# Performance work log

Hardware: AMD Instinct MI355X
Metric: run time of the kernel (lower is better)

The kernel has to match this reference:

```python
"""Hybrid streaming-encoder trunk: DEPTH layers of a macaron block whose middle sub-layer runs three
chunk-causal token mixers in parallel (Griffin-style gated merge), followed by a final RMSNorm.

Per layer:
  x = x + 0.5 * SwiGLU_1(RMSNorm(x))
  h = RMSNorm(x)
  [conv | retention | attention] columns = h @ W_in          (one combined input projection)
  y_A = B * causal_depthwise_conv3(C * u)                     (short gated convolution, 512 ch)
  y_B = silu(g) * HeadNorm(chunkwise retention(q, k, v))      (4 heads, multi-scale decay, rotary q/k)
  y_C = banded chunk attention + clipped relative bias        (8 heads, own chunk + 8 previous chunks)
  m   = sum_i sigmoid(h @ Wg_i) * (y_i @ Wb_i)                 (per-channel gated merge, D_MODEL wide)
  x = x + m @ W_out                                           (one output projection)
  x = x + 0.5 * SwiGLU_2(RMSNorm(x))
out = RMSNorm_final(x)

Input  x: (BATCH, SEQ, D_MODEL) float32.  Output: (BATCH, SEQ, D_MODEL).
"""
import jax, jax.numpy as jnp
from jax import lax

D_MODEL = 1024
BATCH = 8
SEQ = 8192
DEPTH = 2

CHUNK = 64
D_FF = 2816
BRANCH_W = 512
N_BRANCH = 3
CONV_W = 3
H_RET = 4
DK_RET = BRANCH_W // H_RET
DV_RET = BRANCH_W // H_RET
H_ATT = 8
DH_ATT = BRANCH_W // H_ATT
N_PREV_CHUNKS = 8
BAND = (N_PREV_CHUNKS + 1) * CHUNK
REL_CLIP = 128
N_REL = 2 * REL_CLIP + 1
IN_COLS = 3 * BRANCH_W + 4 * BRANCH_W + 3 * BRANCH_W
EPS = 1e-6
NEG_INF = -1e30
ROPE_BASE = 10000.0


def _rmsnorm(x, w):
    xf = x.astype(jnp.float32)
    xf = xf * lax.rsqrt(jnp.mean(xf * xf, axis=-1, keepdims=True) + EPS)
    return (xf * w.astype(jnp.float32)).astype(x.dtype)


def _swiglu(h, w_gate, w_up, w_down):
    return (jax.nn.silu(h @ w_gate) * (h @ w_up)) @ w_down


def _short_gated_conv(u, b_gate, c_gate, conv_w):
    z = c_gate * u
    zp = jnp.pad(z, ((0, 0), (CONV_W - 1, 0), (0, 0)))
    s = z.shape[1]
    conv = sum(conv_w[j] * zp[:, j:j + s] for j in range(CONV_W))
    return b_gate * conv


def _rotary(x, cos, sin):
    half = x.shape[-1] // 2
    x1, x2 = x[..., :half], x[..., half:]
    c = cos[None, :, None, :]
    s_ = sin[None, :, None, :]
    return jnp.concatenate([x1 * c - x2 * s_, x1 * s_ + x2 * c], axis=-1).astype(x.dtype)


def _retention(q, k, v, g):
    """Chunkwise-recurrent retention, chunk-causal (decay gamma^|n-m| inside a chunk).
    q,k: (B,S,H_RET,DK_RET) rotated; v: (B,S,H_RET,DV_RET); g: (B,S,BRANCH_W). Returns (B,S,BRANCH_W)."""
    bsz, s = q.shape[:2]
    nc = s // CHUNK
    log_gamma = jnp.log1p(-jnp.exp2(-5.0 - jnp.arange(H_RET, dtype=jnp.float32)))
    pos = jnp.arange(CHUNK, dtype=jnp.float32)
    d_intra = jnp.exp(log_gamma[:, None, None] * jnp.abs(pos[:, None] - pos[None, :]))
    q_decay = jnp.exp(log_gamma[:, None] * (pos + 1.0))
    k_decay = jnp.exp(log_gamma[:, None] * (CHUNK - 1.0 - pos))
    chunk_decay = jnp.exp(log_gamma * CHUNK)

    def to_chunks(t):
        return t.astype(jnp.float32).reshape(bsz, nc, CHUNK, H_RET, -1).transpose(1, 0, 3, 2, 4)

    qc = to_chunks(q) * (DK_RET ** -0.5)
    kc, vc = to_chunks(k), to_chunks(v)

    def step(state, qkv):
        qb, kb, vb = qkv
        inner = jnp.einsum('bhnk,bhmk->bhnm', qb, kb) * d_intra[None]
        o = jnp.einsum('bhnm,bhmv->bhnv', inner, vb) \
            + jnp.einsum('bhnk,bhkv->bhnv', qb * q_decay[None, :, :, None], state)
        state = state * chunk_decay[None, :, None, None] \
            + jnp.einsum('bhmk,bhmv->bhkv', kb * k_decay[None, :, :, None], vb)
        return state, o

    s0 = jnp.zeros((bsz, H_RET, DK_RET, DV_RET), jnp.float32)
    _, o = lax.scan(step, s0, (qc, kc, vc))
    o = o.transpose(1, 0, 3, 2, 4).reshape(bsz, s, H_RET, DV_RET)
    o = o * lax.rsqrt(jnp.mean(o * o, axis=-1, keepdims=True) + EPS)
    o = o.reshape(bsz, s, BRANCH_W).astype(g.dtype)
    return jax.nn.silu(g) * o


def _chunk_band_attention(q, k, v, rel_bias):
    """Each query chunk attends to its own chunk and the previous N_PREV_CHUNKS chunks.
    q,k,v: (B,S,H_ATT,DH_ATT); rel_bias: (H_ATT, N_REL). Returns (B,S,BRANCH_W)."""
    bsz, s = q.shape[:2]
    nc = s // CHUNK
    pad = N_PREV_CHUNKS * CHUNK
    qc = q.reshape(bsz, nc, CHUNK, H_ATT, DH_ATT).transpose(1, 0, 3, 2, 4)
    kp = jnp.pad(k, ((0, 0), (pad, 0), (0, 0), (0, 0))).transpose(0, 2, 1, 3)
    vp = jnp.pad(v, ((0, 0), (pad, 0), (0, 0), (0, 0))).transpose(0, 2, 1, 3)
    n = jnp.arange(CHUNK)
    m = jnp.arange(BAND)
    dist = (pad + n)[:, None] - m[None, :]
    idx = jnp.clip(dist, -REL_CLIP, REL_CLIP) + REL_CLIP
    bias = rel_bias[:, idx].astype(jnp.float32)
    scale = DH_ATT ** -0.5

    def one_chunk(args):
        c, q_blk = args
        kb = lax.dynamic_slice_in_dim(kp, c * CHUNK, BAND, axis=2)
        vb = lax.dynamic_slice_in_dim(vp, c * CHUNK, BAND, axis=2)
        sc = jnp.einsum('bhnd,bhmd->bhnm', q_blk, kb).astype(jnp.float32) * scale + bias[None]
        valid = m >= (N_PREV_CHUNKS - c) * CHUNK
        sc = jnp.where(valid[None, None, None, :], sc, NEG_INF)
        p = jax.nn.softmax(sc, axis=-1).astype(vb.dtype)
        return jnp.einsum('bhnm,bhmd->bhnd', p, vb)

    out = lax.map(one_chunk, (jnp.arange(nc), qc))
    return out.transpose(1, 0, 3, 2, 4).reshape(bsz, s, BRANCH_W)


def setup_inputs(seed: int = 0) -> dict:
    key = jax.random.key(seed)
    ks = jax.random.split(key, 20)
    f32 = jnp.float32

    def w(k, shape, fan_in):
        return jax.random.normal(k, shape, f32) * (fan_in ** -0.5)

    def gain(k, shape):
        return 1.0 + 0.05 * jax.random.normal(k, shape, f32)

    return {
        "x": jax.random.normal(ks[0], (BATCH, SEQ, D_MODEL), f32),
        "ffn1_norm": gain(ks[1], (DEPTH, D_MODEL)),
        "ffn1_w_gate": w(ks[2], (DEPTH, D_MODEL, D_FF), D_MODEL),
        "ffn1_w_up": w(ks[3], (DEPTH, D_MODEL, D_FF), D_MODEL),
        "ffn1_w_down": w(ks[4], (DEPTH, D_FF, D_MODEL), D_FF),
        "mix_norm": gain(ks[5], (DEPTH, D_MODEL)),
        "w_in": w(ks[6], (DEPTH, D_MODEL, IN_COLS), D_MODEL),
        "conv_w": w(ks[7], (DEPTH, CONV_W, BRANCH_W), CONV_W),
        "rel_bias": 0.5 * jax.random.normal(ks[8], (DEPTH, H_ATT, N_REL), f32),
        "w_branch": w(ks[9], (DEPTH, N_BRANCH, BRANCH_W, D_MODEL), BRANCH_W),
        "w_merge_gate": w(ks[10], (DEPTH, N_BRANCH, D_MODEL, D_MODEL), D_MODEL),
        "w_out": w(ks[11], (DEPTH, D_MODEL, D_MODEL), D_MODEL),
        "ffn2_norm": gain(ks[12], (DEPTH, D_MODEL)),
        "ffn2_w_gate": w(ks[13], (DEPTH, D_MODEL, D_FF), D_MODEL),
        "ffn2_w_up": w(ks[14], (DEPTH, D_MODEL, D_FF), D_MODEL),
        "ffn2_w_down": w(ks[15], (DEPTH, D_FF, D_MODEL), D_FF),
        "final_norm": gain(ks[16], (D_MODEL,)),
    }


def reference(x, ffn1_norm, ffn1_w_gate, ffn1_w_up, ffn1_w_down, mix_norm, w_in, conv_w,
              rel_bias, w_branch, w_merge_gate, w_out, ffn2_norm, ffn2_w_gate, ffn2_w_up,
              ffn2_w_down, final_norm):
    bsz, s, _ = x.shape
    inv_freq = ROPE_BASE ** (-jnp.linspace(0.0, 1.0, DK_RET // 2, dtype=jnp.float32))
    ang = jnp.arange(s, dtype=jnp.float32)[:, None] * inv_freq[None, :]
    cos, sin = jnp.cos(ang), jnp.sin(ang)
    split_pts = [BRANCH_W * i for i in range(1, IN_COLS // BRANCH_W)]

    for l in range(DEPTH):
        x = x + 0.5 * _swiglu(_rmsnorm(x, ffn1_norm[l]), ffn1_w_gate[l], ffn1_w_up[l], ffn1_w_down[l])

        h = _rmsnorm(x, mix_norm[l])
        cols = jnp.split(h @ w_in[l], split_pts, axis=-1)
        cu, cb, cc, rq, rk, rv, rg, aq, ak, av = cols

        y_conv = _short_gated_conv(cu, cb, cc, conv_w[l])

        rq = _rotary(rq.reshape(bsz, s, H_RET, DK_RET), cos, sin)
        rk = _rotary(rk.reshape(bsz, s, H_RET, DK_RET), cos, sin)
        y_ret = _retention(rq, rk, rv.reshape(bsz, s, H_RET, DV_RET), rg)

        y_att = _chunk_band_attention(aq.reshape(bsz, s, H_ATT, DH_ATT),
                                      ak.reshape(bsz, s, H_ATT, DH_ATT),
                                      av.reshape(bsz, s, H_ATT, DH_ATT), rel_bias[l])

        merged = sum(jax.nn.sigmoid(h @ w_merge_gate[l, i]) * (y @ w_branch[l, i])
                     for i, y in enumerate((y_conv, y_ret, y_att)))
        x = x + merged @ w_out[l]

        x = x + 0.5 * _swiglu(_rmsnorm(x, ffn2_norm[l]), ffn2_w_gate[l], ffn2_w_up[l], ffn2_w_down[l])

    return _rmsnorm(x, final_norm)
```

## Files before the change

### kernel.hip

```cpp
#include <hip/hip_runtime.h>
#include <hip/hip_cooperative_groups.h>
#include <cstdio>
#include <cstdint>
#include <cmath>
namespace cg = cooperative_groups;

#ifndef MK_MULTI
#define MK_MULTI 0
#endif

#ifndef PROBE
#define PROBE 0
#endif
#ifndef PH_MASK
#define PH_MASK 0x1ff
#endif
#define HAS(x) (((PH_MASK) >> (x)) & 1)
#define DI __device__ __forceinline__
#define LAS __attribute__((address_space(3)))
typedef unsigned short bf16_t;
typedef short bf16x8 __attribute__((ext_vector_type(8)));
typedef float f32x4 __attribute__((ext_vector_type(4)));
typedef float f32x16 __attribute__((ext_vector_type(16)));
typedef unsigned u32x4 __attribute__((ext_vector_type(4)));
// ... 234 lines not shown
#pragma unroll
            for (int m = 0; m < 4; ++m) {
                const int rl = u.pm * BM + ai * HALF + wr * 64 + m * 16 + fr; const float rs = __shfl(ai ? rs1 : rs0, m * 16 + fr);
                if (pn >= 20) {
#pragma unroll
                    for (int bj = 0; bj < 2; ++bj) { const f32x4 a0 = acc[ai][bj][m][0] * rs, a1 = acc[ai][bj][m][1] * rs;
                        u32x4 w; w.x = pk2(sigm(a0[0]), sigm(a0[1])); w.y = pk2(sigm(a0[2]), sigm(a0[3])); w.z = pk2(sigm(a1[0]), sigm(a1[1])); w.w = pk2(sigm(a1[2]), sigm(a1[3]));
                        *(u32x4*)(G + (size_t)rl * GZ + (pn - 20) * BM + bj * HALF + wc * 32 + 8 * fq) = w; }
                } else if (pn >= 6 && pn < 10) {
                    const int pos = (row0 + rl) & (SEQ - 1), hh = wc >> 1, dd0 = 32 * (wc & 1) + 8 * fq;
                    const f32x4 c0 = *(const f32x4*)(cosT + pos * 64 + dd0), c1 = *(const f32x4*)(cosT + pos * 64 + dd0 + 4);
                    const f32x4 s0 = *(const f32x4*)(sinT + pos * 64 + dd0), s1 = *(const f32x4*)(sinT + pos * 64 + dd0 + 4);
                    const f32x4 x10 = acc[ai][0][m][0] * rs, x11 = acc[ai][0][m][1] * rs, x20 = acc[ai][1][m][0] * rs, x21 = acc[ai][1][m][1] * rs;
                    const f32x4 y10 = x10 * c0 - x20 * s0, y11 = x11 * c1 - x21 * s1, y20 = x10 * s0 + x20 * c0, y21 = x11 * s1 + x21 * c1;
                    u32x4 w1, w2; w1.x = pk2(y10[0], y10[1]); w1.y = pk2(y10[2], y10[3]); w1.z = pk2(y11[0], y11[1]); w1.w = pk2(y11[2], y11[3]);
                    w2.x = pk2(y20[0], y20[1]); w2.y = pk2(y20[2], y20[3]); w2.z = pk2(y21[0], y21[1]); w2.w = pk2(y21[2], y21[3]);
                    bf16_t* p = cols + (size_t)rl * INC + pn * BM + hh * 128 + dd0;
                    *(u32x4*)p = w1; *(u32x4*)(p + 64) = w2;
                } else {
#pragma unroll
                    for (int bj = 0; bj < 2; ++bj) { const f32x4 a0 = acc[ai][bj][m][0] * rs, a1 = acc[ai][bj][m][1] * rs;
                        u32x4 w; w.x = pk2(a0[0], a0[1]); w.y = pk2(a0[2], a0[3]); w.z = pk2(a1[0], a1[1]); w.w = pk2(a1[2], a1[3]);
                        *(u32x4*)(cols + (size_t)rl * INC + pn * BM + bj * HALF + wc * 32 + 8 * fq) = w; }
                }
            }
    }
};
struct EpiBranch {
    const bf16_t* Gt; bf16_t* Mb; int dry;
    DI void operator()(const f32x4 (&acc)[2][2][4][2], const Unit& u, int wr, int wc, int fr, int fq) const {
        const int br = u.pn >> 2, pc = u.pn & 3;
#pragma unroll
        for (int ai = 0; ai < 2; ++ai) {
            u32x4 gv[4][2], mv[4][2];
#pragma unroll
            for (int m = 0; m < 4; ++m)
#pragma unroll
                for (int bj = 0; bj < 2; ++bj) { const int rl = u.pm * BM + ai * HALF + wr * 64 + m * 16 + fr;
                    gv[m][bj] = *(const u32x4*)(Gt + (size_t)rl * GZ + u.pn * BM + bj * HALF + wc * 32 + 8 * fq);
                    if (br) mv[m][bj] = *(const u32x4*)(Mb + (size_t)rl * DM + pc * BM + bj * HALF + wc * 32 + 8 * fq); else mv[m][bj] = (u32x4){0u, 0u, 0u, 0u}; }
            asm volatile("" ::: "memory");
#pragma unroll
            for (int m = 0; m < 4; ++m)
#pragma unroll
                for (int bj = 0; bj < 2; ++bj) {
                    const int rl = u.pm * BM + ai * HALF + wr * 64 + m * 16 + fr; const u32x4 g = gv[m][bj], mm = mv[m][bj];
                    const f32x4 a0 = acc[ai][bj][m][0], a1 = acc[ai][bj][m][1];
                    u32x4 w; w.x = pk2(bflo(mm.x) + bflo(g.x) * a0[0], bfhi(mm.x) + bfhi(g.x) * a0[1]); w.y = pk2(bflo(mm.y) + bflo(g.y) * a0[2], bfhi(mm.y) + bfhi(g.y) * a0[3]);
                    w.z = pk2(bflo(mm.z) + bflo(g.z) * a1[0], bfhi(mm.z) + bfhi(g.z) * a1[1]); w.w = pk2(bflo(mm.w) + bflo(g.w) * a1[2], bfhi(mm.w) + bfhi(g.w) * a1[3]);
                    if (!dry) *(u32x4*)(Mb + (size_t)rl * DM + pc * BM + bj * HALF + wc * 32 + 8 * fq) = w;
                }
            asm volatile("" ::: "memory");
        }
    }
};
}

struct Params { const float* in[17]; float* out; unsigned char* ws; int lo, hi; float invf[64]; };
enum { I_X = 0, I_F1N, I_F1G, I_F1U, I_F1D, I_MN, I_WIN, I_CW, I_RB, I_WB, I_WMG, I_WO, I_F2N, I_F2G, I_F2U, I_F2D, I_FN };

struct WJob { const float* src; int ld, K, N; const float* gain; bf16_t* dst; int Kdst, koff, mode, rowoff; };
DI WJob get_job(const Params& P, int l, int j) {
    WJob w; unsigned char* wl = P.ws + WS_WT + (size_t)l * WLAYER;
    w.gain = nullptr; w.koff = 0; w.mode = 0; w.rowoff = 0;
    if (j == 0 || j == 1 || j == 11 || j == 12) {
        const bool second = j >= 11; const bool up = (j == 1 || j == 12);
        w.src = P.in[second ? (up ? I_F2U : I_F2G) : (up ? I_F1U : I_F1G)] + (size_t)l * DM * DFF; w.ld = DFF; w.K = DM; w.N = DFF;
        w.gain = P.in[second ? I_F2N : I_F1N] + l * DM; w.dst = (bf16_t*)(wl + (second ? WO6 : WO1)); w.Kdst = DM; w.mode = 1; w.rowoff = up ? 128 : 0;
    } else if (j == 2 || j == 13) {
        w.src = P.in[j == 2 ? I_F1D : I_F2D] + (size_t)l * DFF * DM; w.ld = DM; w.K = DFF; w.N = DM; w.dst = (bf16_t*)(wl + (j == 2 ? WO2 : WO7)); w.Kdst = DFF;
    } else if (j == 3) {
        w.src = P.in[I_WIN] + (size_t)l * DM * INC; w.ld = INC; w.K = DM; w.N = INC; w.gain = P.in[I_MN] + l * DM; w.dst = (bf16_t*)(wl + WO3); w.Kdst = DM; w.mode = 2;
    } else if (j >= 4 && j <= 6) {
        const int i = j - 4; w.src = P.in[I_WMG] + (size_t)(l * 3 + i) * DM * DM; w.ld = DM; w.K = DM; w.N = DM; w.gain = P.in[I_MN] + l * DM; w.dst = (bf16_t*)(wl + WO3); w.Kdst = DM; w.rowoff = INC + i * DM;
    } else if (j >= 7 && j <= 9) {
        const int i = j - 7; w.src = P.in[I_WB] + (size_t)(l * 3 + i) * 512 * DM; w.ld = DM; w.K = 512; w.N = DM; w.dst = (bf16_t*)(wl + WO4); w.Kdst = 512; w.rowoff = i * DM;
    } else {
        w.src = P.in[I_WO] + (size_t)l * DM * DM; w.ld = DM; w.K = DM; w.N = DM; w.dst = (bf16_t*)(wl + WO5); w.Kdst = DM;
    }
    return w;
}
DI void wt_tile(const WJob& w, int tile, LAS float* scr, int tid) {
    const int nbn = w.N / 64, kb = tile / nbn, nb = tile % nbn, k0 = kb * 64, n0 = nb * 64;
    float scale = 1.f;
    if (w.mode == 2) { if (n0 >= 1536 && n0 < 2048) scale = 0.08838834764831845f; else if (n0 >= 3584 && n0 < 4096) scale = 0.125f * LOG2E; }
#pragma unroll
    for (int i = 0; i < 8; ++i) { const int kk = i * 8 + (tid >> 6), nn = tid & 63;
        float v = w.src[(size_t)(k0 + kk) * w.ld + n0 + nn] * scale; if (w.gain) v *= w.gain[k0 + kk];
        scr[kk * 65 + nn] = v; }
    __syncthreads();
    { const int n = tid >> 3, kc = tid & 7, ng = n0 + n; int row;
      if (w.mode == 1) row = (ng >> 7) * 256 + w.rowoff + (ng & 127);
      else if (w.mode == 2 && ng >= 1536 && ng < 2560) { const int pnn = ng >> 8, cl = ng & 255, hh = cl >> 7, d = cl & 127; row = pnn * 256 + (d < 64 ? hh * 64 + d : 128 + hh * 64 + (d - 64)); }
      else row = w.rowoff + ng;
      const LAS float* s = scr + (8 * kc) * 65 + n;
      u32x4 o; o.x = pk2(s[0], s[65]); o.y = pk2(s[2 * 65], s[3 * 65]); o.z = pk2(s[4 * 65], s[5 * 65]); o.w = pk2(s[6 * 65], s[7 * 65]);
      *(u32x4*)(w.dst + (size_t)row * w.Kdst + w.koff + k0 + 8 * kc) = o; }
    __syncthreads();
}
DI float wave_sum(float v) {
#pragma unroll
    for (int o = 1; o < 64; o <<= 1) v += __shfl_xor(v, o);
    return v;
}
DI void prologue(const Params& P, LAS unsigned char* lds) {
    const int tid = otid(), lane = tid & 63, wid = tid >> 6, G = gridDim.x;
    LAS float* scr = (LAS float*)lds;
    for (int l = 0; l < 2; ++l)
        for (int j = 0; j < 14; ++j) { const WJob w = get_job(P, l, j); const int ntile = (w.K / 64) * (w.N / 64);
            for (int t = obid(); t < ntile; t += G) wt_tile(w, t, scr, tid); }
    if (blockIdx.x == 0) { unsigned* bw = (unsigned*)(P.ws + WS_BAR); for (int i = tid; i < XCD_BAR_WORDS; i += 512) bw[i] = 0u; }
    const float* x = P.in[I_X]; bf16_t* xb = (bf16_t*)(P.ws + WS_XB); float* ssq = (float*)(P.ws + WS_SSQ);
    for (int row = obid() * 8 + wid; row < MTOK; row += G * 8) {
        const f32x4* xr = (const f32x4*)(x + (size_t)row * DM) + lane; float s = 0.f;
        u32x2* o8 = (u32x2*)(xb + (size_t)row * DM) + lane;
#pragma unroll
        for (int j = 0; j < 4; ++j) { const f32x4 v = xr[64 * j]; s += (v.x * v.x + v.y * v.y) + (v.z * v.z + v.w * v.w); u32x2 o; o.x = pk2(v.x, v.y); o.y = pk2(v.z, v.w); o8[64 * j] = o; }
        s = wave_sum(s);
        if (lane < 16) ssq[(size_t)row * 16 + lane] = lane == 0 ? s : 0.f;
    }
    float* cosT = (float*)(P.ws + WS_COS); float* sinT = (float*)(P.ws + WS_SIN);
    for (int idx = obid() * 512 + tid; idx < SEQ * 64; idx += G * 512) {
        const int pos = idx >> 6, i = idx & 63;
        const float ang = (float)pos * P.invf[i];
        const double rev = (double)ang * 0.15915494309189535; const float fr = (float)(rev - floor(rev));
        cosT[idx] = __builtin_amdgcn_cosf(fr); sinT[idx] = __builtin_amdgcn_sinf(fr);
    }
}

DI void conv_phase(const Params& P, int l, int dry = 0) {
    bf16_t* cols = (bf16_t*)(P.ws + WS_COLS); const float* cw = P.in[I_CW] + l * 3 * 512;
    const int gt = obid() * 512 + otid(), stride = gridDim.x * 512;
    for (int it = gt; it < (HROWS / 8) * 64; it += stride) {
        const int cg8 = it & 63, t0 = (it >> 6) * 8, ch = cg8 * 8;
        float w0[8], w1[8], w2[8], z1[8], z2[8];
#pragma unroll
        for (int e = 0; e < 8; ++e) { w0[e] = cw[ch + e]; w1[e] = cw[512 + ch + e]; w2[e] = cw[1024 + ch + e]; z1[e] = 0.f; z2[e] = 0.f; }
        if ((t0 & (SEQ - 1)) != 0) {
            const u32x4 u1 = *(const u32x4*)(cols + (size_t)(t0 - 1) * INC + ch), c1 = *(const u32x4*)(cols + (size_t)(t0 - 1) * INC + 1024 + ch);
            const u32x4 u2 = *(const u32x4*)(cols + (size_t)(t0 - 2) * INC + ch), c2 = *(const u32x4*)(cols + (size_t)(t0 - 2) * INC + 1024 + ch);
#pragma unroll
            for (int e = 0; e < 4; ++e) { z1[2 * e] = bflo(u1[e]) * bflo(c1[e]); z1[2 * e + 1] = bfhi(u1[e]) * bfhi(c1[e]); z2[2 * e] = bflo(u2[e]) * bflo(c2[e]); z2[2 * e + 1] = bfhi(u2[e]) * bfhi(c2[e]); }
        }
#pragma unroll
        for (int e4 = 0; e4 < 8; e4 += 4) {
            u32x4 uu[4], bb[4], cc[4];
#pragma unroll
            for (int q = 0; q < 4; ++q) { const bf16_t* rp = cols + (size_t)(t0 + e4 + q) * INC + ch; uu[q] = *(const u32x4*)rp; bb[q] = *(const u32x4*)(rp + 512); cc[q] = *(const u32x4*)(rp + 1024); }
            asm volatile("" ::: "memory");
#pragma unroll
            for (int q = 0; q < 4; ++q) {
                float y[8];
#pragma unroll
                for (int e = 0; e < 4; ++e) {
                    const float za = bflo(uu[q][e]) * bflo(cc[q][e]), zb = bfhi(uu[q][e]) * bfhi(cc[q][e]);
                    y[2 * e] = bflo(bb[q][e]) * (w0[2 * e] * z2[2 * e] + w1[2 * e] * z1[2 * e] + w2[2 * e] * za);
                    y[2 * e + 1] = bfhi(bb[q][e]) * (w0[2 * e + 1] * z2[2 * e + 1] + w1[2 * e + 1] * z1[2 * e + 1] + w2[2 * e + 1] * zb);
                    z2[2 * e] = z1[2 * e]; z2[2 * e + 1] = z1[2 * e + 1]; z1[2 * e] = za; z1[2 * e + 1] = zb;
                }
                u32x4 o; o.x = pk2(y[0], y[1]); o.y = pk2(y[2], y[3]); o.z = pk2(y[4], y[5]); o.w = pk2(y[6], y[7]);
                if (!dry) *(u32x4*)(cols + (size_t)(t0 + e4 + q) * INC + 512 + ch) = o;
            }
            asm volatile("" ::: "memory");
        }
    }
}

constexpr int RS = 136;
DI float ret_lg(int hh) { return log2f(1.0f - exp2f(-5.0f - (float)hh)); }
DI void ret_local_unit(const Params& P, LAS unsigned char* lds, int unit) {
    const int tid = otid(), wid = tid >> 6, lane = tid & 63, r = lane & 31, h = lane >> 5;
    const int bl = unit >> 6, hh = (unit >> 4) & 3, seg = unit & 15, rowbase = bl * SEQ + seg * 512;
    const bf16_t* cols = (const bf16_t*)(P.ws + WS_COLS); float* T = (float*)(P.ws + WS_T) + (size_t)unit * 16384;
    LAS bf16_t* Ks = (LAS bf16_t*)lds; LAS bf16_t* Vs = Ks + 64 * RS;
    const float lg = ret_lg(hh);
    const int a = wid >> 1, b0 = (wid & 1) * 2, tg = (lane >> 4) & 1, tq = (lane & 15) >> 2, tp = lane & 3;
    f32x16 acc[2];
#pragma unroll
    for (int i = 0; i < 16; ++i) { acc[0][i] = 0.f; acc[1][i] = 0.f; }
    for (int c = 0; c < 8; ++c) {
        __syncthreads();
#pragma unroll
        for (int e = 0; e < 2; ++e) { const int idx = tid + 512 * e, row = idx >> 4, sg = idx & 15;
            const bf16_t* gp = cols + (size_t)(rowbase + c * 64 + row) * INC + hh * 128 + sg * 8;
            const u32x4 kv = *(const u32x4*)(gp + 2048), vv = *(const u32x4*)(gp + 2560);
            const float sc = exp2f(lg * (float)(511 - (c * 64 + row)));
            u32x4 ks; ks.x = pk2(bflo(kv.x) * sc, bfhi(kv.x) * sc); ks.y = pk2(bflo(kv.y) * sc, bfhi(kv.y) * sc); ks.z = pk2(bflo(kv.z) * sc, bfhi(kv.z) * sc); ks.w = pk2(bflo(kv.w) * sc, bfhi(kv.w) * sc);
            *(LAS u32x4*)(Ks + row * RS + sg * 8) = ks; *(LAS u32x4*)(Vs + row * RS + sg * 8) = vv; }
        __syncthreads();
#pragma unroll
        for (int s = 0; s < 4; ++s) {
            const int tr0 = (16 * s + 8 * h + tq) * RS + 16 * tg + 4 * tp;
            const bf16x8 af = cat8(trd(Ks + tr0 + 32 * a), trd(Ks + tr0 + 4 * RS + 32 * a));
            const bf16x8 bf0 = cat8(trd(Vs + tr0 + 32 * b0), trd(Vs + tr0 + 4 * RS + 32 * b0)), bf1 = cat8(trd(Vs + tr0 + 32 * (b0 + 1)), trd(Vs + tr0 + 4 * RS + 32 * (b0 + 1)));
            acc[0] = MFMA32(af, bf0, acc[0]); acc[1] = MFMA32(af, bf1, acc[1]);
        }
    }
#pragma unroll
    for (int bb = 0; bb < 2; ++bb)
#pragma unroll
        for (int i = 0; i < 16; ++i) T[(size_t)(32 * a + crow(i, h)) * 128 + 32 * (b0 + bb) + r] = acc[bb][i];
}
DI void ret_scan_unit(const Params& P, LAS unsigned char* lds, int unit, int dry = 0) {
    const int tid = otid(), wid = tid >> 6, lane = tid & 63, r = lane & 31, h = lane >> 5;
    const int bl = unit >> 6, hh = (unit >> 4) & 3, seg = unit & 15, rowbase = bl * SEQ + seg * 512;
    bf16_t* cols = (bf16_t*)(P.ws + WS_COLS); const float* T = (const float*)(P.ws + WS_T);
    LAS bf16_t* Qs = (LAS bf16_t*)lds; LAS bf16_t* Ks = Qs + 64 * RS; LAS bf16_t* Kd = Ks + 64 * RS; LAS bf16_t* Vs = Kd + 64 * RS; LAS bf16_t* St = Vs + 64 * RS;
    LAS float* red = (LAS float*)(St + 128 * RS);
    const float lg = ret_lg(hh);
    const int a = wid >> 1, b0 = (wid & 1) * 2, nt = wid >> 2, vt = wid & 3, tg = (lane >> 4) & 1, tq = (lane & 15) >> 2, tp = lane & 3;
    f32x16 Sacc[2];
#pragma unroll
    for (int i = 0; i < 16; ++i) { Sacc[0][i] = 0.f; Sacc[1][i] = 0.f; }
    for (int p = 0; p < seg; ++p) {
        const float f = exp2f(lg * 512.0f * (float)(seg - 1 - p)); const float* Tp = T + (size_t)(unit - seg + p) * 16384;
#pragma unroll
        for (int bb = 0; bb < 2; ++bb)
#pragma unroll
            for (int i = 0; i < 16; ++i) Sacc[bb][i] += f * Tp[(size_t)(32 * a + crow(i, h)) * 128 + 32 * (b0 + bb) + r];
    }
    const float g64 = exp2f(lg * 64.0f);
    u32x4 pq[2], pk[2], pv[2];
#pragma unroll
    for (int e = 0; e < 2; ++e) { const int idx = tid + 512 * e, row = idx >> 4, sg = idx & 15; const bf16_t* gp = cols + (size_t)(rowbase + row) * INC + hh * 128 + sg * 8;
        pq[e] = *(const u32x4*)(gp + 1536); pk[e] = *(const u32x4*)(gp + 2048); pv[e] = *(const u32x4*)(gp + 2560); }
    __syncthreads();
    for (int c = 0; c < 8; ++c) {
#pragma unroll
        for (int bb = 0; bb < 2; ++bb)
#pragma unroll
            for (int g4 = 0; g4 < 4; ++g4) { u32x2 w; w.x = pk2(Sacc[bb][4 * g4], Sacc[bb][4 * g4 + 1]); w.y = pk2(Sacc[bb][4 * g4 + 2], Sacc[bb][4 * g4 + 3]);
                *(LAS u32x2*)(St + (32 * (b0 + bb) + r) * RS + 32 * a + 8 * g4 + 4 * h) = w; }
#pragma unroll
        for (int e = 0; e < 2; ++e) { const int idx = tid + 512 * e, row = idx >> 4, sg = idx & 15;
            const u32x4 qv = pq[e], kv = pk[e], vv = pv[e];
            const float sc = ex2(lg * (float)(63 - row));
            u32x4 ks; ks.x = pk2(bflo(kv.x) * sc, bfhi(kv.x) * sc); ks.y = pk2(bflo(kv.y) * sc, bfhi(kv.y) * sc); ks.z = pk2(bflo(kv.z) * sc, bfhi(kv.z) * sc); ks.w = pk2(bflo(kv.w) * sc, bfhi(kv.w) * sc);
            *(LAS u32x4*)(Qs + row * RS + sg * 8) = qv; *(LAS u32x4*)(Ks + row * RS + sg * 8) = kv; *(LAS u32x4*)(Kd + row * RS + sg * 8) = ks; *(LAS u32x4*)(Vs + row * RS + sg * 8) = vv; }
        __syncthreads();
        if (c + 1 < 8) {
#pragma unroll
            for (int e = 0; e < 2; ++e) { const int idx = tid + 512 * e, row = idx >> 4, sg = idx & 15; const bf16_t* gp = cols + (size_t)(rowbase + (c + 1) * 64 + row) * INC + hh * 128 + sg * 8;
                pq[e] = *(const u32x4*)(gp + 1536); pk[e] = *(const u32x4*)(gp + 2048); pv[e] = *(const u32x4*)(gp + 2560); }
        }
        f32x16 pT[2];
#pragma unroll
        for (int i = 0; i < 16; ++i) { pT[0][i] = 0.f; pT[1][i] = 0.f; }
#pragma unroll
        for (int ks = 0; ks < 8; ++ks) {
            const bf16x8 qf = *(const LAS bf16x8*)(Qs + (32 * nt + r) * RS + 16 * ks + 8 * h);
            const bf16x8 k0 = *(const LAS bf16x8*)(Ks + r * RS + 16 * ks + 8 * h), k1 = *(const LAS bf16x8*)(Ks + (32 + r) * RS + 16 * ks + 8 * h);
            pT[0] = MFMA32(k0, qf, pT[0]); pT[1] = MFMA32(k1, qf, pT[1]);
        }
        const int nq = 32 * nt + r;
#pragma unroll
        for (int mt = 0; mt < 2; ++mt)
#pragma unroll
            for (int i = 0; i < 16; ++i) { const int mm = 32 * mt + crow(i, h); const int dd = nq > mm ? nq - mm : mm - nq; pT[mt][i] *= ex2(lg * (float)dd); }
        f32x16 O1, O2;
#pragma unroll
        for (int i = 0; i < 16; ++i) { O1[i] = 0.f; O2[i] = 0.f; }
#pragma unroll
        for (int mt = 0; mt < 2; ++mt)
#pragma unroll
            for (int s = 0; s < 2; ++s) {
                const bf16x8 af = pack8(pT[mt][8 * s], pT[mt][8 * s + 1], pT[mt][8 * s + 2], pT[mt][8 * s + 3], pT[mt][8 * s + 4], pT[mt][8 * s + 5], pT[mt][8 * s + 6], pT[mt][8 * s + 7]);
                const int tr0 = (32 * mt + 16 * s + 4 * h + tq) * RS + 32 * vt + 16 * tg + 4 * tp;
                const bf16x8 bf = cat8(trd(Vs + tr0), trd(Vs + tr0 + 8 * RS));
                O1 = MFMA32(af, bf, O1);
            }
#pragma unroll
        for (int ks = 0; ks < 8; ++ks) {
            const bf16x8 qf = *(const LAS bf16x8*)(Qs + (32 * nt + r) * RS + 16 * ks + 8 * h);
            const bf16x8 sf = *(const LAS bf16x8*)(St + (32 * vt + r) * RS + 16 * ks + 8 * h);
            O2 = MFMA32(qf, sf, O2);
        }
#pragma unroll
        for (int i = 0; i < 16; ++i) { const int n = 32 * nt + crow(i, h); O1[i] += ex2(lg * (float)(n + 1)) * O2[i]; }
#pragma unroll
        for (int i = 0; i < 16; ++i) { float v = O1[i] * O1[i];
            v += __shfl_xor(v, 1); v += __shfl_xor(v, 2); v += __shfl_xor(v, 4); v += __shfl_xor(v, 8); v += __shfl_xor(v, 16);
            if (r == 0) red[(32 * nt + crow(i, h)) * 4 + vt] = v; }
#pragma unroll
        for (int i = 0; i < 16; ++i) { Sacc[0][i] *= g64; Sacc[1][i] *= g64; }
#pragma unroll
        for (int s = 0; s < 4; ++s) {
            const int tr0 = (16 * s + 8 * h + tq) * RS + 16 * tg + 4 * tp;
            const bf16x8 af = cat8(trd(Kd + tr0 + 32 * a), trd(Kd + tr0 + 4 * RS + 32 * a));
            const bf16x8 bf0 = cat8(trd(Vs + tr0 + 32 * b0), trd(Vs + tr0 + 4 * RS + 32 * b0)), bf1 = cat8(trd(Vs + tr0 + 32 * (b0 + 1)), trd(Vs + tr0 + 4 * RS + 32 * (b0 + 1)));
            Sacc[0] = MFMA32(af, bf0, Sacc[0]); Sacc[1] = MFMA32(af, bf1, Sacc[1]);
        }
        __syncthreads();
#pragma unroll
        for (int i = 0; i < 16; ++i) { const int n = 32 * nt + crow(i, h); const f32x4 q = *(const LAS f32x4*)(red + n * 4);
            const float rn = __builtin_amdgcn_rsqf(((q.x + q.y) + (q.z + q.w)) * (1.f / 128.f) + EPS);
            bf16_t* gp = cols + (size_t)(rowbase + c * 64 + n) * INC + 3072 + hh * 128 + 32 * vt + r;
            const float gv = bf2f(*gp); const bf16_t yv = f2bf(gv * sigm(gv) * O1[i] * rn); if (!dry) *gp = yv; }
        __syncthreads();
    }
}

constexpr int VS = 72;
constexpr int ATT_BIAS_OFF = 0, ATT_SCR_OFF = 8704, ATT_V_OFF = 10240;
DI void attn_scores(f32x16 (&sT)[2], const bf16_t* kbase, const bf16x8 (&qf)[4], int r, int h) {
#pragma unroll
    for (int i = 0; i < 16; ++i) { sT[0][i] = 0.f; sT[1][i] = 0.f; }
    bf16x8 kf[2][4];
#pragma unroll
    for (int t = 0; t < 2; ++t)
#pragma unroll
        for (int d0 = 0; d0 < 4; ++d0) kf[t][d0] = *(const bf16x8*)(kbase + (size_t)(32 * t + r) * INC + 16 * d0 + 8 * h);
#pragma unroll
    for (int d0 = 0; d0 < 4; ++d0) { sT[0] = MFMA32(kf[0][d0], qf[d0], sT[0]); sT[1] = MFMA32(kf[1][d0], qf[d0], sT[1]); }
}
DI void attn_bias(f32x16 (&sT)[2], const LAS float* bt, int j, int n, int h) {
    if (j <= 5) { const float b = bt[256];
#pragma unroll
        for (int i = 0; i < 16; ++i) { sT[0][i] += b; sT[1][i] += b; }
    } else {
#pragma unroll
        for (int t = 0; t < 2; ++t)
#pragma unroll
            for (int i = 0; i < 16; ++i) { const int mm = 32 * t + crow(i, h); int dist = 64 * (8 - j) + n - mm; dist = dist > 128 ? 128 : dist; sT[t][i] += bt[dist + 128]; }
    }
}
DI void attn_unit(bf16_t* cols, LAS unsigned char* lds, int wid, int lane, int bl, int hh, int c, int qh, int dry) {
    const int r = lane & 31, h = lane >> 5;
    const LAS float* bt = (const LAS float*)(lds + ATT_BIAS_OFF) + hh * 264;
    LAS float* scr = (LAS float*)(lds + ATT_SCR_OFF) + wid * 32;
    LAS bf16_t* Vs = (LAS bf16_t*)(lds + ATT_V_OFF + wid * (64 * VS * 2));
    const int seqbase = bl * SEQ, tq0 = seqbase + c * 64 + 32 * qh, n = 32 * qh + r;
    bf16x8 qf[4];
#pragma unroll
    for (int d0 = 0; d0 < 4; ++d0) qf[d0] = *(const bf16x8*)(cols + (size_t)(tq0 + r) * INC + 3584 + hh * 64 + 16 * d0 + 8 * h);
    const int j0 = c >= 8 ? 0 : 8 - c;
    float mx = -1e30f;
    for (int j = j0; j <= 8; ++j) {
        f32x16 sT[2]; attn_scores(sT, cols + (size_t)(seqbase + (c - 8 + j) * 64) * INC + 4096 + hh * 64, qf, r, h); attn_bias(sT, bt, j, n, h);
#pragma unroll
        for (int i = 0; i < 16; ++i) mx = fmaxf(mx, fmaxf(sT[0][i], sT[1][i]));
    }
    mx = fmaxf(mx, __shfl_xor(mx, 32));
    f32x16 O[2]; float lsum = 0.f;
#pragma unroll
    for (int i = 0; i < 16; ++i) { O[0][i] = 0.f; O[1][i] = 0.f; }
    for (int j = j0; j <= 8; ++j) {
        const size_t tk0 = (size_t)(seqbase + (c - 8 + j) * 64);
#pragma unroll
        for (int e = 0; e < 8; ++e) { const int idx = e * 64 + lane, row = idx >> 3, sg = idx & 7;
            const u32x4 v = *(const u32x4*)(cols + (tk0 + row) * INC + 4608 + hh * 64 + sg * 8); *(LAS u32x4*)(Vs + row * VS + sg * 8) = v; }
        f32x16 sT[2]; attn_scores(sT, cols + tk0 * INC + 4096 + hh * 64, qf, r, h); attn_bias(sT, bt, j, n, h);
#pragma unroll
        for (int t = 0; t < 2; ++t)
#pragma unroll
            for (int i = 0; i < 16; ++i) { const float p = ex2(sT[t][i] - mx); sT[t][i] = p; lsum += p; }
        asm volatile("s_waitcnt lgkmcnt(0)" ::: "memory");
#pragma unroll
        for (int t = 0; t < 2; ++t)
#pragma unroll
            for (int s = 0; s < 2; ++s) {
                const bf16x8 af = pack8(sT[t][8 * s], sT[t][8 * s + 1], sT[t][8 * s + 2], sT[t][8 * s + 3], sT[t][8 * s + 4], sT[t][8 * s + 5], sT[t][8 * s + 6], sT[t][8 * s + 7]);
#pragma unroll
                for (int dh = 0; dh < 2; ++dh) { bf16x8 bf;
#pragma unroll
                    for (int jj = 0; jj < 8; ++jj) bf[jj] = (short)Vs[(32 * t + 16 * s + 8 * (jj >> 2) + 4 * h + (jj & 3)) * VS + 32 * dh + r];
                    O[dh] = MFMA32(af, bf, O[dh]); }
            }
        asm volatile("s_waitcnt lgkmcnt(0)" ::: "memory");
    }
    lsum += __shfl_xor(lsum, 32);
    if (h == 0) scr[r] = lsum;
    asm volatile("s_waitcnt lgkmcnt(0)" ::: "memory");
#pragma unroll
    for (int i = 0; i < 16; ++i) { const int q = crow(i, h); const float inv = __builtin_amdgcn_rcpf(scr[q]);
        bf16_t* op = cols + (size_t)(tq0 + q) * INC + 3584 + hh * 64 + r;
        const bf16_t o0 = f2bf(O[0][i] * inv), o1 = f2bf(O[1][i] * inv); if (!dry) { op[0] = o0; op[32] = o1; } }
    asm volatile("s_waitcnt lgkmcnt(0)" ::: "memory");
}
DI void attn_phase(const Params& P, LAS unsigned char* lds, int l, int dry = 0) {
    const int tid = otid(), lane = tid & 63, wid = __builtin_amdgcn_readfirstlane(tid >> 6);
    LAS float* bias = (LAS float*)(lds + ATT_BIAS_OFF); const float* rb = P.in[I_RB] + l * 8 * 257;
    __syncthreads();
    for (int i = tid; i < 8 * 257; i += 512) bias[(i / 257) * 264 + (i % 257)] = rb[i] * LOG2E;
    __syncthreads();
    bf16_t* cols = (bf16_t*)(P.ws + WS_COLS);
    for (int u = obid() * 8 + wid; u < 8192; u += gridDim.x * 8) {
        const int qh = u & 1, c = (u >> 1) & 127, hh = (u >> 8) & 7, bl = u >> 11;
        attn_unit(cols, lds, wid, lane, bl, hh, c, qh, dry);
    }
}

DI void final_norm(const Params& P, int dry = 0) {
    const int tid = otid(), lane = tid & 63, wid = tid >> 6; const float* ssq = (const float*)(P.ws + WS_SSQ); const float* w = P.in[I_FN];
    for (int row = obid() * 8 + wid; row < MTOK; row += gridDim.x * 8) {
        const float rs = row_rstd(ssq, row); f32x4* xr = (f32x4*)(P.out + (size_t)row * DM) + lane; const f32x4* wr = (const f32x4*)w + lane;
#pragma unroll
        for (int j = 0; j < 4; ++j) { const f32x4 v = xr[64 * j], g = wr[64 * j]; const f32x4 o = v * rs * g; if (!dry) xr[64 * j] = o; }
    }
}


#define XB_TMO      128
#define XB_XCNT(j)  (256  + 64 * (j))
#define XB_XSUB(j)  (1280 + 64 * (j))
#define XB_XGEN(j)  (2304 + 64 * (j))
#define XB_TOP      3328
#define XB_TOPGEN   3392
#define XB_SPIN_CAP (1u << 22)
DI unsigned xb_ld(unsigned* p)              { return __hip_atomic_load(p, __ATOMIC_RELAXED, __HIP_MEMORY_SCOPE_AGENT); }
DI unsigned xb_add(unsigned* p, unsigned v) { return __hip_atomic_fetch_add(p, v, __ATOMIC_RELAXED, __HIP_MEMORY_SCOPE_AGENT); }
DI unsigned xb_xcc_id() { return (unsigned)__builtin_amdgcn_s_getreg((3 << 11) | 20) & 0xFu; }
#define XB_SPIN(cond, bar) do { unsigned _sp = 0; while (cond) { __builtin_amdgcn_s_sleep(1); \
    if ((++_sp & 255u) == 0u) { if (xb_ld(&(bar)[XB_TMO])) break; if (_sp > XB_SPIN_CAP) { atomicAdd(&(bar)[XB_TMO], 1u); break; } } } } while (0)
struct XcdBarrier { unsigned* bar; unsigned x; volatile LAS unsigned* st; };
DI XcdBarrier xcd_barrier_post(unsigned* bar, volatile LAS unsigned* st) {
    XcdBarrier b; b.bar = bar; b.x = xb_xcc_id(); b.st = st;
    if (threadIdx.x == 0) (void)xb_add(&bar[XB_XCNT(b.x)], 1u);
    return b;
}
DI void xcd_barrier_complete(unsigned* bar, unsigned x, unsigned& nloc, unsigned& nx) {
    const unsigned G = gridDim.x * gridDim.y * gridDim.z;
    unsigned sum, cnt, mine, sp = 0u;
    for (;;) {
        sum = 0u; cnt = 0u; mine = 0u;
#pragma unroll
        for (unsigned j = 0; j < 16; ++j) { const unsigned c = xb_ld(&bar[XB_XCNT(j)]); sum += c; cnt += (c > 0u) ? 1u : 0u; mine = (j == x) ? c : mine; }
        if (sum == G) break;
        __builtin_amdgcn_s_sleep(1);
        if ((++sp & 255u) == 0u) { if (xb_ld(&bar[XB_TMO])) break; if (sp > XB_SPIN_CAP) { atomicAdd(&bar[XB_TMO], 1u); break; } }
    }
    nloc = mine > 0u ? mine : 1u; nx = cnt > 0u ? cnt : 1u;
}
DI void xcd_barrier(const XcdBarrier& b) {
    asm volatile("s_waitcnt vmcnt(0)" ::: "memory");
    __syncthreads();
    if (threadIdx.x == 0) {
        unsigned* bar = b.bar;
        __builtin_amdgcn_s_waitcnt(0);
        unsigned nloc = b.st[0], nx = b.st[1];
        if (nloc == 0u) { xcd_barrier_complete(bar, b.x, nloc, nx); b.st[0] = nloc; b.st[1] = nx; }
        const unsigned old = xb_add(&bar[XB_XSUB(b.x)], 1u);
        const unsigned gen = old / nloc;
        if (old + 1u == (gen + 1u) * nloc) {
            __builtin_amdgcn_fence(__ATOMIC_RELEASE, "agent");
            asm volatile("s_waitcnt vmcnt(0)" ::: "memory");
            const unsigned og = xb_add(&bar[XB_TOP], 1u);
            const unsigned tg = og / nx;
            if (og + 1u == (tg + 1u) * nx) xb_add(&bar[XB_TOPGEN], 1u);
            else XB_SPIN(xb_ld(&bar[XB_TOPGEN]) == tg, bar);
            __builtin_amdgcn_fence(__ATOMIC_ACQUIRE, "agent");
            xb_add(&bar[XB_XGEN(b.x)], 1u);
            asm volatile("s_waitcnt vmcnt(0)" ::: "memory");
        } else {
            XB_SPIN(xb_ld(&bar[XB_XGEN(b.x)]) == gen, bar);
            __builtin_amdgcn_fence(__ATOMIC_ACQUIRE, "agent");
            asm volatile("s_waitcnt vmcnt(0)" ::: "memory");
        }
    }
    __syncthreads();
}

constexpr int NPHASE = 30;
__global__ void __launch_bounds__(512, 2) fwd_kernel(Params Parg) {
    extern __shared__ __attribute__((aligned(16))) unsigned char lds_raw[];
    LAS unsigned char* lds = (LAS unsigned char*)lds_raw;
    const int G = gridDim.x;
    typedef const __attribute__((address_space(4))) Params* KP;
    const KP Pk = (KP)__builtin_amdgcn_kernarg_segment_ptr();
    const int ph_lo = Pk->lo, ph_hi = Pk->hi;
#define XB ((bf16_t*)(ws + WS_XB))
#define COLS ((bf16_t*)(ws + WS_COLS))
#define GB ((bf16_t*)(ws + WS_G))
#define HID ((bf16_t*)(ws + WS_HID))
#define SSQ ((float*)(ws + WS_SSQ))
    volatile LAS unsigned* MISC = (volatile LAS unsigned*)(lds + 131072 + 64);
    if (threadIdx.x < 4) MISC[threadIdx.x] = 0u;
    __syncthreads();
    XcdBarrier bar; bar.bar = (unsigned*)(Pk->ws + WS_BAR); bar.x = 0; bar.st = MISC;
    for (int ph = ph_lo; ph < ph_hi; ++ph) {
        if (ph > ph_lo) {
            if (ph == ph_lo + 1) { cg::this_grid().sync(); bar = xcd_barrier_post((unsigned*)(Pk->ws + WS_BAR), MISC); }
            else xcd_barrier(bar);
        }
        KP Pp = Pk; asm volatile("" : "+s"(Pp));
        const Params& P = *(const Params*)Pp;
        unsigned char* ws = P.ws;
        if (ph == 0) { prologue(P, lds); if (PROBE == 3) prologue(P, lds); continue; }
        if (ph == NPHASE - 1) { if (PROBE == 3) final_norm(P, P.hi != 12345); final_norm(P); continue; }
        const int l = (ph - 1) / 14, k = (ph - 1) % 14;
        unsigned char* wl = ws + WS_WT + (size_t)l * WLAYER;
        pg8::StaticOrder S;
        if (k == 0 || k == 12) {
            pg8::Gemm g{XB, (const bf16_t*)(wl + (k == 0 ? WO1 : WO6)), DM, DM}; S.init(MTOK, 2 * DFF, G, obid());
            pg8::EpiGateUp E{HID, SSQ}; for (int rep = 0; rep < (PROBE == 2 ? 2 : 1); ++rep) pg8::gemm_phase<pg8::EpiGateUp>(lds, g, S, E);
        } else if (k == 1 || k == 13) {
            pg8::Gemm g{HID, (const bf16_t*)(wl + (k == 1 ? WO2 : WO7)), DFF, DFF}; S.init(MTOK, DM, G, obid());
            pg8::EpiResid E{(l == 0 && k == 1) ? P.in[I_X] : (const float*)nullptr, (l == 1 && k == 13) ? P.out : (float*)nullptr, XB, SSQ, 0.5f, 0, 0};
#if PROBE == 4
            { pg8::EpiResid Ed = E; Ed.dry = (P.hi != 12345); pg8::gemm_phase<pg8::EpiResid>(lds, g, S, Ed); }
#endif
            pg8::gemm_phase<pg8::EpiResid>(lds, g, S, E);
        } else {
            const int half = (k - 2) / 5, kk = (k - 2) % 5, row0 = half * HROWS;
            if (kk == 0) {
                pg8::Gemm g{XB + (size_t)row0 * DM, (const bf16_t*)(wl + WO3), DM, DM}; S.init(HROWS, NCAT, G, obid());
                pg8::EpiInProj E{COLS, GB, SSQ, (const float*)(ws + WS_COS), (const float*)(ws + WS_SIN), row0}; for (int rep = 0; rep < (PROBE == 2 ? 2 : 1); ++rep) pg8::gemm_phase<pg8::EpiInProj>(lds, g, S, E);
            } else if (kk == 1) {
#if PROBE == 1
                if (P.hi != 12345) { for (int u = obid(); u < 256; u += G) ret_local_unit(P, lds, u); conv_phase(P, l, P.hi != 12345); }
#endif
                if (HAS(4)) { for (int u = obid(); u < 256; u += G) ret_local_unit(P, lds, u);
                conv_phase(P, l); }
            } else if (kk == 2) {
#if PROBE == 1
                if (P.hi != 12345) { for (int u = obid(); u < 256; u += G) ret_scan_unit(P, lds, u, P.hi != 12345); attn_phase(P, lds, l, P.hi != 12345); }
#endif
                if (HAS(5)) for (int u = obid(); u < 256; u += G) ret_scan_unit(P, lds, u);
                if (HAS(6)) attn_phase(P, lds, l);
            } else if (kk == 3) {
                pg8::Gemm g{COLS, (const bf16_t*)(wl + WO4), 512, INC}; S.init(HROWS, DM, G, obid(), 1);
                pg8::EpiBranch E{GB, (bf16_t*)(ws + WS_MB), 0};
                pg8::gemm_phase<pg8::EpiBranch, true>(lds, g, S, E);
            } else {
                pg8::Gemm g{(const bf16_t*)(ws + WS_MB), (const bf16_t*)(wl + WO5), DM, DM}; S.init(HROWS, DM, G, obid());
                pg8::EpiResid E{nullptr, nullptr, XB, SSQ, 1.0f, row0, 0};
#if PROBE == 4
                { pg8::EpiResid Ed = E; Ed.dry = (P.hi != 12345); pg8::gemm_phase<pg8::EpiResid>(lds, g, S, Ed); }
#endif
                pg8::gemm_phase<pg8::EpiResid>(lds, g, S, E);
            }
        }
    }
}

extern "C" void kernel_launch(void* const* d_in, const int* in_sizes, int n_in, void* d_out, int out_size, void* d_ws, size_t ws_size, hipStream_t stream) {
    static int grid = 0;
    if (grid == 0) {
        if (n_in != 17 || out_size != MTOK * DM || ws_size < WS_END) { fprintf(stderr, "kernel_launch: unexpected shapes (n_in %d out %d ws %zu)\n", n_in, out_size, ws_size); grid = -1; return; }
        int dev = 0, cus = 0, per_cu = 0;
        (void)hipGetDevice(&dev); (void)hipDeviceGetAttribute(&cus, hipDeviceAttributeMultiprocessorCount, dev);
        (void)hipFuncSetAttribute((const void*)fwd_kernel, hipFuncAttributeMaxDynamicSharedMemorySize, LDS_BYTES);
        if (hipOccupancyMaxActiveBlocksPerMultiprocessor(&per_cu, (const void*)fwd_kernel, 512, LDS_BYTES) != hipSuccess || per_cu < 1) per_cu = 1;
        (void)hipGetLastError();
        if (cus <= 0) cus = 256;
        grid = cus * per_cu;
    }
    if (grid < 0) return;
    Params p{};
    for (int i = 0; i < 17; ++i) p.in[i] = (const float*)d_in[i];
    p.out = (float*)d_out; p.ws = (unsigned char*)d_ws;
    for (int i = 0; i < 64; ++i) p.invf[i] = powf(10000.0f, -((float)i / 63.0f));
#if MK_MULTI
    for (int ph = 0; ph < NPHASE; ++ph) { p.lo = ph; p.hi = ph + 1; hipLaunchKernelGGL(fwd_kernel, dim3(grid), dim3(512), LDS_BYTES, stream, p); }
#else
    p.lo = 0; p.hi = NPHASE;
    void* args[] = {&p};
    hipError_t e = hipLaunchCooperativeKernel((const void*)fwd_kernel, dim3(grid), dim3(512), args, LDS_BYTES, stream);
    if (e != hipSuccess) fprintf(stderr, "cooperative launch failed: %s (grid %d)\n", hipGetErrorString(e), grid);
#endif
}
```

Before: 9.863 ms.

## Use single-pass online softmax with prefetched K/V and transposed LDS reads in band attention

The banded attention unit used two passes over the key chunks: one to find the row max and one to compute probabilities and P·V. It now makes a single pass with an online-softmax running max, rescaling the output accumulators through LDS only when some row's max increases. The next chunk's K and V tiles are prefetched into registers while the current chunk is processed. V fragments are read with transposed LDS loads instead of eight scalar LDS reads each. This removes the second round of QK^T MFMAs and K loads and hides global latency, at the cost of more registers and extra rescale work and synchronisation.

```diff
diff --git a/kernel.hip b/kernel.hip
--- a/kernel.hip
+++ b/kernel.hip
@@ -560,17 +560,6 @@
 
 constexpr int VS = 72;
 constexpr int ATT_BIAS_OFF = 0, ATT_SCR_OFF = 8704, ATT_V_OFF = 10240;
-DI void attn_scores(f32x16 (&sT)[2], const bf16_t* kbase, const bf16x8 (&qf)[4], int r, int h) {
-#pragma unroll
-    for (int i = 0; i < 16; ++i) { sT[0][i] = 0.f; sT[1][i] = 0.f; }
-    bf16x8 kf[2][4];
-#pragma unroll
-    for (int t = 0; t < 2; ++t)
-#pragma unroll
-        for (int d0 = 0; d0 < 4; ++d0) kf[t][d0] = *(const bf16x8*)(kbase + (size_t)(32 * t + r) * INC + 16 * d0 + 8 * h);
-#pragma unroll
-    for (int d0 = 0; d0 < 4; ++d0) { sT[0] = MFMA32(kf[0][d0], qf[d0], sT[0]); sT[1] = MFMA32(kf[1][d0], qf[d0], sT[1]); }
-}
 DI void attn_bias(f32x16 (&sT)[2], const LAS float* bt, int j, int n, int h) {
     if (j <= 5) { const float b = bt[256];
 #pragma unroll
@@ -583,7 +572,7 @@
     }
 }
 DI void attn_unit(bf16_t* cols, LAS unsigned char* lds, int wid, int lane, int bl, int hh, int c, int qh, int dry) {
-    const int r = lane & 31, h = lane >> 5;
+    const int r = lane & 31, h = lane >> 5, tg = (lane >> 4) & 1, tq = (lane & 15) >> 2, tp = lane & 3;
     const LAS float* bt = (const LAS float*)(lds + ATT_BIAS_OFF) + hh * 264;
     LAS float* scr = (LAS float*)(lds + ATT_SCR_OFF) + wid * 32;
     LAS bf16_t* Vs = (LAS bf16_t*)(lds + ATT_V_OFF + wid * (64 * VS * 2));
@@ -592,37 +581,68 @@
 #pragma unroll
     for (int d0 = 0; d0 < 4; ++d0) qf[d0] = *(const bf16x8*)(cols + (size_t)(tq0 + r) * INC + 3584 + hh * 64 + 16 * d0 + 8 * h);
     const int j0 = c >= 8 ? 0 : 8 - c;
-    float mx = -1e30f;
-    for (int j = j0; j <= 8; ++j) {
-        f32x16 sT[2]; attn_scores(sT, cols + (size_t)(seqbase + (c - 8 + j) * 64) * INC + 4096 + hh * 64, qf, r, h); attn_bias(sT, bt, j, n, h);
-#pragma unroll
-        for (int i = 0; i < 16; ++i) mx = fmaxf(mx, fmaxf(sT[0][i], sT[1][i]));
-    }
-    mx = fmaxf(mx, __shfl_xor(mx, 32));
-    f32x16 O[2]; float lsum = 0.f;
+    bf16x8 kf[2][4]; u32x4 vv[8];
+    { const bf16_t* kb = cols + (size_t)(seqbase + (c - 8 + j0) * 64) * INC + 4096 + hh * 64;
+#pragma unroll
+      for (int t = 0; t < 2; ++t)
+#pragma unroll
+          for (int d0 = 0; d0 < 4; ++d0) kf[t][d0] = *(const bf16x8*)(kb + (size_t)(32 * t + r) * INC + 16 * d0 + 8 * h);
+#pragma unroll
+      for (int e = 0; e < 8; ++e) { const int idx = e * 64 + lane; vv[e] = *(const u32x4*)(kb + 512 + (size_t)(idx >> 3) * INC + (idx & 7) * 8); } }
+    float mrow = -1e30f, lsum = 0.f;
+    f32x16 O[2];
 #pragma unroll
     for (int i = 0; i < 16; ++i) { O[0][i] = 0.f; O[1][i] = 0.f; }
     for (int j = j0; j <= 8; ++j) {
-        const size_t tk0 = (size_t)(seqbase + (c - 8 + j) * 64);
-#pragma unroll
-        for (int e = 0; e < 8; ++e) { const int idx = e * 64 + lane, row = idx >> 3, sg = idx & 7;
-            const u32x4 v = *(const u32x4*)(cols + (tk0 + row) * INC + 4608 + hh * 64 + sg * 8); *(LAS u32x4*)(Vs + row * VS + sg * 8) = v; }
-        f32x16 sT[2]; attn_scores(sT, cols + tk0 * INC + 4096 + hh * 64, qf, r, h); attn_bias(sT, bt, j, n, h);
+        const bf16_t* kbn = cols + (size_t)(seqbase + (c - 7 + j) * 64) * INC + 4096 + hh * 64;
+        f32x16 sT[2];
+#pragma unroll
+        for (int i = 0; i < 16; ++i) { sT[0][i] = 0.f; sT[1][i] = 0.f; }
+#pragma unroll
+        for (int d0 = 0; d0 < 4; ++d0) { sT[0] = MFMA32(kf[0][d0], qf[d0], sT[0]); sT[1] = MFMA32(kf[1][d0], qf[d0], sT[1]); }
+        asm volatile("" ::: "memory");
+        if (j < 8) {
+#pragma unroll
+            for (int t = 0; t < 2; ++t)
+#pragma unroll
+                for (int d0 = 0; d0 < 4; ++d0) kf[t][d0] = *(const bf16x8*)(kbn + (size_t)(32 * t + r) * INC + 16 * d0 + 8 * h);
+        }
+        asm volatile("" ::: "memory");
+        attn_bias(sT, bt, j, n, h);
+        float mx = fmaxf(sT[0][0], sT[1][0]);
+#pragma unroll
+        for (int i = 1; i < 16; ++i) mx = fmaxf(mx, fmaxf(sT[0][i], sT[1][i]));
+        mx = fmaxf(mx, __shfl_xor(mx, 32));
+        if (__any(mx > mrow)) {
+            const float mnew = fmaxf(mrow, mx), alpha = ex2(mrow - mnew); mrow = mnew; lsum *= alpha;
+            if (h == 0) scr[r] = alpha;
+            asm volatile("s_waitcnt lgkmcnt(0)" ::: "memory");
+#pragma unroll
+            for (int g4 = 0; g4 < 4; ++g4) { const f32x4 a4 = *(const LAS f32x4*)(scr + 8 * g4 + 4 * h);
+#pragma unroll
+                for (int e = 0; e < 4; ++e) { O[0][4 * g4 + e] *= a4[e]; O[1][4 * g4 + e] *= a4[e]; } }
+            asm volatile("s_waitcnt lgkmcnt(0)" ::: "memory");
+        }
 #pragma unroll
         for (int t = 0; t < 2; ++t)
 #pragma unroll
-            for (int i = 0; i < 16; ++i) { const float p = ex2(sT[t][i] - mx); sT[t][i] = p; lsum += p; }
+            for (int i = 0; i < 16; ++i) { const float p = ex2(sT[t][i] - mrow); sT[t][i] = p; lsum += p; }
+#pragma unroll
+        for (int e = 0; e < 8; ++e) { const int idx = e * 64 + lane; *(LAS u32x4*)(Vs + (idx >> 3) * VS + (idx & 7) * 8) = vv[e]; }
         asm volatile("s_waitcnt lgkmcnt(0)" ::: "memory");
+        if (j < 8) {
+#pragma unroll
+            for (int e = 0; e < 8; ++e) { const int idx = e * 64 + lane; vv[e] = *(const u32x4*)(kbn + 512 + (size_t)(idx >> 3) * INC + (idx & 7) * 8); }
+        }
+        asm volatile("" ::: "memory");
 #pragma unroll
         for (int t = 0; t < 2; ++t)
 #pragma unroll
             for (int s = 0; s < 2; ++s) {
                 const bf16x8 af = pack8(sT[t][8 * s], sT[t][8 * s + 1], sT[t][8 * s + 2], sT[t][8 * s + 3], sT[t][8 * s + 4], sT[t][8 * s + 5], sT[t][8 * s + 6], sT[t][8 * s + 7]);
-#pragma unroll
-                for (int dh = 0; dh < 2; ++dh) { bf16x8 bf;
-#pragma unroll
-                    for (int jj = 0; jj < 8; ++jj) bf[jj] = (short)Vs[(32 * t + 16 * s + 8 * (jj >> 2) + 4 * h + (jj & 3)) * VS + 32 * dh + r];
-                    O[dh] = MFMA32(af, bf, O[dh]); }
+                const int tr0 = (32 * t + 16 * s + 4 * h + tq) * VS + 16 * tg + 4 * tp;
+#pragma unroll
+                for (int dh = 0; dh < 2; ++dh) { const bf16x8 bf = cat8(trd(Vs + tr0 + 32 * dh), trd(Vs + tr0 + 8 * VS + 32 * dh)); O[dh] = MFMA32(af, bf, O[dh]); }
             }
         asm volatile("s_waitcnt lgkmcnt(0)" ::: "memory");
     }
```

Result: faster. 9.277 ms (-5.9%).
